# Kernel optimization log

Hardware: AMD Instinct MI355X
Metric: run time of the kernel (lower is better)

The kernel has to match this reference:

```python
import math
import jax
import jax.numpy as jnp
from jax import lax

D_MODEL = 1024
BATCH = 4
SEQ = 8192
DEPTH = 2

GRID_W = 64
CTX_LEN = 256
EPS = 1e-6
SUBLN_EPS = 1e-5

FN_GROUPS = 4
FN_GROUP_DIM = 64
FN_WIDTH = FN_GROUPS * FN_GROUP_DIM

HY_WIDTH = 256
HY_ORDER = 2
HY_SHORT = 3
HY_EMB_BANDS = 16
HY_EMB_DIM = 1 + 2 * HY_EMB_BANDS
HY_FILTER_ORDER = 64
HY_DECAY_TARGET = 1e-2
HY_FAST_DECAY = 0.3
HY_SLOW_DECAY = 1.5

DA_HEADS = 4
DA_QK_DIM = 64
DA_V_DIM = 2 * DA_QK_DIM
DA_WIDTH = DA_HEADS * DA_V_DIM
ROPE_BASE = 10000.0
Q_BLOCK = 128

N_BRANCHES = 3
COL_F = FN_WIDTH
COL_HY = (HY_ORDER + 1) * HY_WIDTH
COL_QK = DA_HEADS * 2 * DA_QK_DIM
COL_V = DA_WIDTH
COL_G = N_BRANCHES * D_MODEL
OFF_F = 0
OFF_HY = OFF_F + COL_F
OFF_Q = OFF_HY + COL_HY
OFF_K = OFF_Q + COL_QK
OFF_V = OFF_K + COL_QK
OFF_G = OFF_V + COL_V
IN_COLS = OFF_G + COL_G

N_EXPERTS = 32
TOP_K = 4
D_EXPERT = 1024
SWIGLU_ALPHA = 1.702
SWIGLU_LIMIT = 7.0
MOE_BLOCK = 256


def rms_norm(x, g, eps=EPS):
    x32 = x.astype(jnp.float32)
    y = x32 * lax.rsqrt(jnp.mean(x32 * x32, axis=-1, keepdims=True) + eps)
    return (y * g.astype(jnp.float32)).astype(x.dtype)


def modulate(h, shift, scale):
    return h * (1 + scale) + shift


def fourier_mix(u):
    b, l, _ = u.shape
    ug = u.astype(jnp.float32).reshape(b, l, FN_GROUPS, FN_GROUP_DIM)
    y = jnp.fft.fftn(ug, axes=(1, 3), norm='ortho').real
    return y.reshape(b, l, FN_WIDTH).astype(u.dtype)


def short_conv(u, w, b):
    l = u.shape[1]
    r = HY_SHORT // 2
    up = jnp.pad(u, ((0, 0), (r, r), (0, 0)))
    return sum(up[:, j:j + l] * w[j] for j in range(HY_SHORT)) + b


def hyena_filter_spectra(l, p):
    t = jnp.linspace(0.0, 1.0, l, dtype=jnp.float32)[:, None]
    ang = (2.0 * math.pi / l) * jnp.arange(l, dtype=jnp.float32)[:, None]
    bands = jnp.linspace(1e-4, HY_EMB_BANDS - 1, HY_EMB_BANDS, dtype=jnp.float32)[None, :]
    emb = jnp.concatenate([t, jnp.cos(bands * ang), -jnp.sin(bands * ang)], axis=-1)
    z = jnp.sin(p['hy_freq1'] * (emb @ p['hy_w1'] + p['hy_b1']))
    z = jnp.sin(p['hy_freq2'] * (z @ p['hy_w2'] + p['hy_b2']))
    h = (z @ p['hy_w3'] + p['hy_b3']).astype(jnp.float32).reshape(l, HY_ORDER, 2, HY_WIDTH)
    deltas = jnp.abs(jnp.linspace(math.log(HY_DECAY_TARGET) / HY_SLOW_DECAY,
                                  math.log(HY_DECAY_TARGET) / HY_FAST_DECAY, HY_WIDTH, dtype=jnp.float32))
    h = h * jnp.exp(-t * deltas)[:, None, None, :]
    h_fwd, h_bwd = h[:, :, 0], h[:, :, 1]
    filt = jnp.concatenate([h_fwd, jnp.zeros((1, HY_ORDER, HY_WIDTH), jnp.float32), h_bwd[1:][::-1]], axis=0)
    filt = filt / jnp.sum(jnp.abs(filt), axis=0, keepdims=True)
    return jnp.fft.rfft(filt, axis=0)


def long_conv(u, spec, bias):
    l = u.shape[1]
    u32 = u.astype(jnp.float32)
    uf = jnp.fft.rfft(u32, n=2 * l, axis=1)
    y = jnp.fft.irfft(uf * spec[None], n=2 * l, axis=1)[:, :l]
    return (y + u32 * bias).astype(u.dtype)


def hyena_mix(z, p, spec):
    z = short_conv(z, p['hy_conv_w'], p['hy_conv_b'])
    v, x1, x2 = jnp.split(z, HY_ORDER + 1, axis=-1)
    y = x1 * long_conv(v, spec[:, 0], p['hy_bias'][0])
    return x2 * long_conv(y, spec[:, 1], p['hy_bias'][1])


def axial_rope_tables(n_lat):
    rows = n_lat // GRID_W
    row = jnp.repeat(jnp.arange(rows), GRID_W)
    col = jnp.tile(jnp.arange(GRID_W), rows)
    pos = jnp.stack([row, col], axis=-1).astype(jnp.float32)
    n_freq = DA_QK_DIM // 4
    inv = ROPE_BASE ** (-jnp.arange(n_freq, dtype=jnp.float32) / n_freq)
    ang = pos[:, :, None] * inv
    return jnp.cos(ang), jnp.sin(ang)


def apply_axial_rope(t, cos, sin):
    tr = t.reshape(t.shape[:-1] + (2, 2, DA_QK_DIM // 4))
    a, b = tr[..., 0, :], tr[..., 1, :]
    c = cos[None, :, None, None]
    s = sin[None, :, None, None]
    out = jnp.stack([a * c - b * s, b * c + a * s], axis=-2)
    return out.reshape(t.shape).astype(t.dtype)


def diff_attend(q, k, v, lam):
    s = jnp.einsum('bqhmd,bkhmd->bhmqk', q, k).astype(jnp.float32) * (DA_QK_DIM ** -0.5)
    pr = jax.nn.softmax(s, axis=-1)
    a = pr[:, :, 0] - lam * pr[:, :, 1]
    return jnp.einsum('bhqk,bkhe->bqhe', a.astype(v.dtype), v)


def latent_diff_attention(q, k_all, v_all, lam):
    b, l = q.shape[:2]
    nb = l // Q_BLOCK
    qb = q.reshape((b, nb, Q_BLOCK) + q.shape[2:]).swapaxes(0, 1)
    o = lax.map(lambda blk: diff_attend(blk, k_all, v_all, lam), qb)
    return o.swapaxes(0, 1).reshape(b, l, DA_HEADS, DA_V_DIM)


def mixer_merge(proj, attn_heads, spec, p, lam_init):
    y_f = fourier_mix(proj[..., OFF_F:OFF_HY]) @ p['w_f']
    y_h = hyena_mix(proj[..., OFF_HY:OFF_Q], p, spec) @ p['w_h']
    o = rms_norm(attn_heads, p['subln_g'], SUBLN_EPS) * (1.0 - lam_init)
    y_a = o.reshape(o.shape[:2] + (DA_WIDTH,)) @ p['w_a']
    g_f, g_h, g_a = jnp.split(jax.nn.sigmoid(proj[..., OFF_G:]), N_BRANCHES, axis=-1)
    return (g_f * y_f + g_h * y_h + g_a * y_a) @ p['w_o']


def swiglu_clamped(u):
    x_glu, x_lin = u[..., ::2], u[..., 1::2]
    x_glu = jnp.minimum(x_glu, SWIGLU_LIMIT)
    x_lin = jnp.clip(x_lin, -SWIGLU_LIMIT, SWIGLU_LIMIT)
    return x_glu * jax.nn.sigmoid(SWIGLU_ALPHA * x_glu) * (x_lin + 1)


def moe_ffn(h, p):
    t_tok, d = h.shape
    logits = (h @ p['w_router'] + p['b_router']).astype(jnp.float32)
    top_v, top_i = lax.top_k(logits, TOP_K)
    gate = jax.nn.softmax(top_v, axis=-1)
    n_assign = t_tok * TOP_K
    flat_e = top_i.reshape(-1)
    order = jnp.argsort(flat_e)
    sorted_e = flat_e[order]
    sorted_tok = order // TOP_K
    sorted_gate = gate.reshape(-1)[order]
    counts = jnp.bincount(flat_e, length=N_EXPERTS)
    padded = (counts + MOE_BLOCK - 1) // MOE_BLOCK * MOE_BLOCK
    start = jnp.cumsum(counts) - counts
    pad_end = jnp.cumsum(padded)
    pad_start = pad_end - padded
    dest = pad_start[sorted_e] + jnp.arange(n_assign) - start[sorted_e]
    n_blocks = -(-n_assign // MOE_BLOCK) + N_EXPERTS
    n_rows = n_blocks * MOE_BLOCK
    row_tok = jnp.full((n_rows,), t_tok, jnp.int32).at[dest].set(sorted_tok.astype(jnp.int32))
    row_gate = jnp.zeros((n_rows,), jnp.float32).at[dest].set(sorted_gate)
    blk_exp = jnp.minimum(jnp.searchsorted(pad_end, jnp.arange(n_blocks) * MOE_BLOCK, side='right'), N_EXPERTS - 1)
    h_pad = jnp.concatenate([h, jnp.zeros((1, d), h.dtype)], axis=0)
    w1, b1, w2, b2 = p['w_e1'], p['b_e1'], p['w_e2'], p['b_e2']

    def expert_block(args):
        tok, e = args
        u = h_pad[tok] @ w1[e] + b1[e]
        return swiglu_clamped(u) @ w2[e] + b2[e]

    y = lax.map(expert_block, (row_tok.reshape(n_blocks, MOE_BLOCK), blk_exp))
    y = y.reshape(n_rows, d) * row_gate[:, None].astype(y.dtype)
    return jax.ops.segment_sum(y, row_tok, num_segments=t_tok + 1)[:t_tok]


def hybrid_layer(l, x, xc, c, c_ctx, p, ctx_out):
    b, n_lat, d = x.shape
    n_ctx = xc.shape[1]
    lam_init = 0.8 - 0.6 * math.exp(-0.3 * l)
    lam = (jnp.exp(jnp.sum(p['lam_q'][0] * p['lam_k'][0]).astype(jnp.float32))
           - jnp.exp(jnp.sum(p['lam_q'][1] * p['lam_k'][1]).astype(jnp.float32)) + lam_init)
    mod = jnp.split((jax.nn.silu(c) @ p['w_mod'] + p['b_mod'])[:, None, :], 6, axis=-1)
    mod_c = jnp.split(jax.nn.silu(c_ctx) @ p['w_mod'] + p['b_mod'], 6, axis=-1)

    h = modulate(rms_norm(x, p['norm1_g']), mod[0], mod[1])
    hc = modulate(rms_norm(xc, p['norm1_g']), mod_c[0], mod_c[1])
    proj = h @ p['w_in']
    if ctx_out:
        proj_c = hc @ p['w_in']
        kv_c = proj_c[..., OFF_K:OFF_G]
    else:
        kv_c = hc @ p['w_in'][:, OFF_K:OFF_G]
    k_c = rms_norm(kv_c[..., :COL_QK].reshape(b, n_ctx, DA_HEADS, 2, DA_QK_DIM), p['k_norm_g'])
    v_c = kv_c[..., COL_QK:].reshape(b, n_ctx, DA_HEADS, DA_V_DIM)

    cos, sin = axial_rope_tables(n_lat)
    q = apply_axial_rope(rms_norm(proj[..., OFF_Q:OFF_K].reshape(b, n_lat, DA_HEADS, 2, DA_QK_DIM), p['q_norm_g']), cos, sin)
    k = apply_axial_rope(rms_norm(proj[..., OFF_K:OFF_V].reshape(b, n_lat, DA_HEADS, 2, DA_QK_DIM), p['k_norm_g']), cos, sin)
    v = proj[..., OFF_V:OFF_G].reshape(b, n_lat, DA_HEADS, DA_V_DIM)
    o = latent_diff_attention(q, jnp.concatenate([k, k_c], axis=1), jnp.concatenate([v, v_c], axis=1), lam)
    x_mixed = x + mod[2] * mixer_merge(proj, o, hyena_filter_spectra(n_lat, p), p, lam_init)
    if ctx_out:
        q_c = rms_norm(proj_c[..., OFF_Q:OFF_K].reshape(b, n_ctx, DA_HEADS, 2, DA_QK_DIM), p['q_norm_g'])
        o_c = diff_attend(q_c, k_c, v_c, lam)
        xc = xc + mod_c[2] * mixer_merge(proj_c, o_c, hyena_filter_spectra(n_ctx, p), p, lam_init)
    x = x_mixed

    h2 = modulate(rms_norm(x, p['norm2_g']), mod[3], mod[4]).reshape(b * n_lat, d)
    if ctx_out:
        h2c = modulate(rms_norm(xc, p['norm2_g']), mod_c[3], mod_c[4]).reshape(b * n_ctx, d)
        y = moe_ffn(jnp.concatenate([h2c, h2], axis=0), p)
        xc = xc + mod_c[5] * y[:b * n_ctx].reshape(b, n_ctx, d)
        y_lat = y[b * n_ctx:]
    else:
        y_lat = moe_ffn(h2, p)
    x = x + mod[5] * y_lat.reshape(b, n_lat, d)
    return x, xc


def setup_inputs(seed: int = 0) -> dict:
    key = jax.random.key(seed)
    ks = jax.random.split(key, 35)
    D = D_MODEL
# ... rest of the reference not shown
```

## Files before the change

kernel.hip:

```cpp
#include <hip/hip_runtime.h>
#include <hip/hip_cooperative_groups.h>
#include <cstdio>
namespace cg = cooperative_groups;

#define DI __device__ __forceinline__
typedef unsigned short u16;
typedef __attribute__((ext_vector_type(8))) short bf16x8;
typedef __attribute__((ext_vector_type(4))) short s16x4;
typedef __attribute__((ext_vector_type(16))) float f32x16;
typedef __bf16 bf2_t __attribute__((ext_vector_type(2)));
typedef float fl2_t __attribute__((ext_vector_type(2)));
#define MFMA16(a, b, c) __builtin_amdgcn_mfma_f32_32x32x16_bf16((a), (b), (c), 0, 0, 0)

constexpr int NT = 512;
constexpr int LDS_BYTES = 160 * 1024;
constexpr int NB = 4, L = 8192, D = 1024, T = NB * L, LC = 256, TC = NB * LC, TA = T + TC;
constexpr int NC = 5632, OFF_HY = 256, OFF_Q = 1024, OFF_V = 2048, OFF_G = 2560;
constexpr int LK = L + LC;
constexpr int NR = TA * 4 + 32 * 256;
constexpr float LOG2E = 1.4426950408889634f;

constexpr size_t WL_WIN = 0;
constexpr size_t WL_WF = WL_WIN + (size_t)NC * D * 2;
constexpr size_t WL_WH = WL_WF + (size_t)D * 256 * 2;
// ... 336 lines not shown
          }
        }
      }
      float tot = block_sum(o == 0 ? lsum0 : lsum1, red);
      float inv = 1.f / tot;
      if (lat) {
        fft_lds<16384, false>(s);
        float2* dst = (float2*)(p.ws + O_SPEC) + ((size_t)(l * 2 + o) * 256 + c) * 16384;
#pragma unroll 8
        for (int i = tid; i < 16384; i += NT) { float2 v = s[phys(i)]; dst[i] = make_float2(v.x * inv, v.y * inv); }
      } else {
        float* dst = (float*)(p.ws + O_FILTC) + (size_t)(o * 256 + c) * 512;
        dst[tid] = s[phys(tid)].x * inv;
      }
    }
  }
  __syncthreads();
}

DI void norm_mod_store(const float (&xv)[16], const float* g, const float* shift, const float* scale, u16* Hb, int row, int lane) {
  float ss = 0.f;
#pragma unroll
  for (int i = 0; i < 16; ++i) ss += xv[i] * xv[i];
  ss = wave_sum(ss);
  float rinv = rsqrtf(ss * (1.f / 1024.f) + 1e-6f);
#pragma unroll
  for (int i = 0; i < 4; ++i) {
    int c = (i * 64 + lane) * 4;
    float4 gv = *(const float4*)(g + c), sh = *(const float4*)(shift + c), sc = *(const float4*)(scale + c);
    float h0 = xv[4 * i] * rinv * gv.x * (1.f + sc.x) + sh.x;
    float h1 = xv[4 * i + 1] * rinv * gv.y * (1.f + sc.y) + sh.y;
    float h2 = xv[4 * i + 2] * rinv * gv.z * (1.f + sc.z) + sh.z;
    float h3 = xv[4 * i + 3] * rinv * gv.w * (1.f + sc.w) + sh.w;
    *(uint2*)(Hb + boff(row, c, 1024)) = make_uint2(pack2(h0, h1), pack2(h2, h3));
  }
}

DI void norm1_layer0(const P& p) {
  const int lane = otid() & 63, gw = blockIdx.x * (NT / 64) + (otid() >> 6), nw = gridDim.x * (NT / 64);
  const float* MOD = (const float*)(p.ws + O_MOD);
  u16* H = (u16*)(p.ws + O_H);
  for (int row = gw; row < TA; row += nw) {
    const float* xr = row < T ? p.in[I_X] + (size_t)row * D : p.in[I_CTX] + (size_t)(row - T) * D;
    int mr = row < T ? (row >> 13) : 4;
    float xv[16];
#pragma unroll
    for (int i = 0; i < 4; ++i) { float4 v = *(const float4*)(xr + (i * 64 + lane) * 4); xv[4 * i] = v.x; xv[4 * i + 1] = v.y; xv[4 * i + 2] = v.z; xv[4 * i + 3] = v.w; }
    norm_mod_store(xv, p.in[I_N1G], MOD + mr * 6144, MOD + mr * 6144 + 1024, H, row, lane);
  }
}

constexpr int G_AST = 144;
constexpr int G_ABYTES = 256 * G_AST, G_BBYTES = 128 * G_AST, G_STAGE = G_ABYTES + G_BBYTES;

#define G_LOADR(S, ko) do { S##0 = *(const uint4*)(a0p + (ko)); S##1 = *(const uint4*)(a1p + (ko)); S##2 = *(const uint4*)(a2p + (ko)); \
    S##3 = *(const uint4*)(a3p + (ko)); S##4 = *(const uint4*)(b0p + (ko)); S##5 = *(const uint4*)(b1p + (ko)); } while (0)
#define G_STORER(S, nb) do { *(uint4*)((nb) + wofs) = S##0; *(uint4*)((nb) + wofs + 64 * G_AST) = S##1; *(uint4*)((nb) + wofs + 128 * G_AST) = S##2; \
    *(uint4*)((nb) + wofs + 192 * G_AST) = S##3; *(uint4*)((nb) + G_ABYTES + wofs) = S##4; *(uint4*)((nb) + G_ABYTES + wofs + 64 * G_AST) = S##5; } while (0)

DI void gemm_compute(f32x16 (&acc)[2][2], const unsigned char* As, const unsigned char* Bs) {
  bf16x8 a0 = *(const bf16x8*)(As), a1 = *(const bf16x8*)(As + 32 * G_AST);
  bf16x8 b0 = *(const bf16x8*)(Bs), b1 = *(const bf16x8*)(Bs + 32 * G_AST);
#pragma unroll
  for (int ks = 0; ks < 4; ++ks) {
    bf16x8 na0 = a0, na1 = a1, nb0 = b0, nb1 = b1;
    if (ks < 3) {
      na0 = *(const bf16x8*)(As + (ks + 1) * 32); na1 = *(const bf16x8*)(As + 32 * G_AST + (ks + 1) * 32);
      nb0 = *(const bf16x8*)(Bs + (ks + 1) * 32); nb1 = *(const bf16x8*)(Bs + 32 * G_AST + (ks + 1) * 32);
    }
    acc[0][0] = MFMA16(a0, b0, acc[0][0]);
    acc[0][1] = MFMA16(a0, b1, acc[0][1]);
    acc[1][0] = MFMA16(a1, b0, acc[1][0]);
    acc[1][1] = MFMA16(a1, b1, acc[1][1]);
    a0 = na0; a1 = na1; b0 = nb0; b1 = nb1;
  }
}

DI void gemm_main(f32x16 (&acc)[2][2], const u16* const (&ap)[4], const u16* const (&bp)[2], int K, unsigned char* lds) {
  const int tid = otid(), lane = tid & 63, w = tid >> 6, r = lane & 31, hh = lane >> 5;
  const int wm = w >> 1, wn = w & 1;
  const int wofs = (tid >> 3) * G_AST + (tid & 7) * 16;
  const u16* a0p = ap[0]; const u16* a1p = ap[1]; const u16* a2p = ap[2]; const u16* a3p = ap[3];
  const u16* b0p = bp[0]; const u16* b1p = bp[1];
  uint4 P0, P1, P2, P3, P4, P5;
  const int nk = K >> 6;
  const bool late = w >= 4;
  G_LOADR(P, 0);
  G_STORER(P, lds);
  if (late && nk > 1) G_LOADR(P, 64);
  __syncthreads();
  const unsigned char* As0 = lds + (wm * 64 + r) * G_AST + hh * 16;
  const unsigned char* Bs0 = lds + G_ABYTES + (wn * 64 + r) * G_AST + hh * 16;
  if (!late) {
    for (int kt = 0; kt < nk; ++kt) {
      const bool more = kt + 1 < nk;
      if (more) G_LOADR(P, (kt + 1) * 64);
      __builtin_amdgcn_sched_barrier(0);
      gemm_compute(acc, As0 + (kt & 1) * G_STAGE, Bs0 + (kt & 1) * G_STAGE);
      __builtin_amdgcn_sched_barrier(0);
      if (more) G_STORER(P, lds + ((kt + 1) & 1) * G_STAGE);
      __syncthreads();
    }
  } else {
    for (int kt = 0; kt < nk; ++kt) {
      if (kt + 1 < nk) G_STORER(P, lds + ((kt + 1) & 1) * G_STAGE);
      __builtin_amdgcn_sched_barrier(0);
      if (kt + 2 < nk) G_LOADR(P, (kt + 2) * 64);
      __builtin_amdgcn_sched_barrier(0);
      gemm_compute(acc, As0 + (kt & 1) * G_STAGE, Bs0 + (kt & 1) * G_STAGE);
      __syncthreads();
    }
  }
}

DI void acc_zero(f32x16 (&acc)[2][2]) {
#pragma unroll
  for (int a = 0; a < 2; ++a)
#pragma unroll
    for (int b = 0; b < 2; ++b)
#pragma unroll
      for (int i = 0; i < 16; ++i) acc[a][b][i] = 0.f;
}

constexpr int G2_ABYTES = 256 * G_AST, G2_STAGE = 2 * G2_ABYTES;
#define G2_LOADR(kt_) do { const size_t ko = (size_t)(kt_) * 16384; R0 = *(const uint4*)(a0p + ko); R1 = *(const uint4*)(a1p + ko); R2 = *(const uint4*)(a2p + ko); R3 = *(const uint4*)(a3p + ko); \
    R4 = *(const uint4*)(b0p + ko); R5 = *(const uint4*)(b0p + 4096 + ko); R6 = *(const uint4*)(b0p + 8192 + ko); R7 = *(const uint4*)(b0p + 12288 + ko); } while (0)
#define G2_STORER(nb) do { *(uint4*)((nb) + wofs) = R0; *(uint4*)((nb) + wofs + 64 * G_AST) = R1; *(uint4*)((nb) + wofs + 128 * G_AST) = R2; *(uint4*)((nb) + wofs + 192 * G_AST) = R3; \
    *(uint4*)((nb) + G2_ABYTES + wofs) = R4; *(uint4*)((nb) + G2_ABYTES + wofs + 64 * G_AST) = R5; *(uint4*)((nb) + G2_ABYTES + wofs + 128 * G_AST) = R6; \
    *(uint4*)((nb) + G2_ABYTES + wofs + 192 * G_AST) = R7; } while (0)

template <bool TR>
DI void gemm256_compute(f32x16 (&acc)[4][2], const unsigned char* As, const unsigned char* Bs) {
  __builtin_amdgcn_s_setprio(2);
  bf16x8 b0 = *(const bf16x8*)(Bs), b1 = *(const bf16x8*)(Bs + 32 * G_AST);
  bf16x8 a0 = *(const bf16x8*)(As), a1 = *(const bf16x8*)(As + 32 * G_AST), a2 = *(const bf16x8*)(As + 64 * G_AST), a3 = *(const bf16x8*)(As + 96 * G_AST);
#pragma unroll
  for (int ks = 0; ks < 4; ++ks) {
    bf16x8 nb0 = b0, nb1 = b1, na0 = a0, na1 = a1, na2 = a2, na3 = a3;
    if (ks < 3) {
      nb0 = *(const bf16x8*)(Bs + (ks + 1) * 32); nb1 = *(const bf16x8*)(Bs + 32 * G_AST + (ks + 1) * 32);
      na0 = *(const bf16x8*)(As + (ks + 1) * 32); na1 = *(const bf16x8*)(As + 32 * G_AST + (ks + 1) * 32);
      na2 = *(const bf16x8*)(As + 64 * G_AST + (ks + 1) * 32); na3 = *(const bf16x8*)(As + 96 * G_AST + (ks + 1) * 32);
    }
    if (TR) {
      acc[0][0] = MFMA16(b0, a0, acc[0][0]); acc[0][1] = MFMA16(b1, a0, acc[0][1]);
      acc[1][0] = MFMA16(b0, a1, acc[1][0]); acc[1][1] = MFMA16(b1, a1, acc[1][1]);
      acc[2][0] = MFMA16(b0, a2, acc[2][0]); acc[2][1] = MFMA16(b1, a2, acc[2][1]);
      acc[3][0] = MFMA16(b0, a3, acc[3][0]); acc[3][1] = MFMA16(b1, a3, acc[3][1]);
    } else {
      acc[0][0] = MFMA16(a0, b0, acc[0][0]); acc[0][1] = MFMA16(a0, b1, acc[0][1]);
      acc[1][0] = MFMA16(a1, b0, acc[1][0]); acc[1][1] = MFMA16(a1, b1, acc[1][1]);
      acc[2][0] = MFMA16(a2, b0, acc[2][0]); acc[2][1] = MFMA16(a2, b1, acc[2][1]);
      acc[3][0] = MFMA16(a3, b0, acc[3][0]); acc[3][1] = MFMA16(a3, b1, acc[3][1]);
    }
    if (ks < 3) {
      __builtin_amdgcn_sched_group_barrier(0x100, 6, 0);
      __builtin_amdgcn_sched_group_barrier(0x008, 8, 0);
    }
    b0 = nb0; b1 = nb1; a0 = na0; a1 = na1; a2 = na2; a3 = na3;
  }
  __builtin_amdgcn_s_setprio(0);
}

template <bool TR = false>
DI void gemm256(f32x16 (&acc)[4][2], const u16* const (&ap)[4], const u16* b0p, int K, unsigned char* lds) {
  const int tid = otid(), lane = tid & 63, w = tid >> 6, r = lane & 31, hh = lane >> 5;
  const int wm = w >> 2, wn = w & 3;
  const int wofs = (tid >> 3) * G_AST + (tid & 7) * 16;
  const u16* a0p = ap[0]; const u16* a1p = ap[1]; const u16* a2p = ap[2]; const u16* a3p = ap[3];
  uint4 R0, R1, R2, R3, R4, R5, R6, R7;
  const int nk = K >> 6;
  const bool late = w >= 4;
  G2_LOADR(0);
  G2_STORER(lds);
  if (late && nk > 1) G2_LOADR(1);
  __syncthreads();
  const unsigned char* As0 = lds + (wm * 128 + r) * G_AST + hh * 16;
  const unsigned char* Bs0 = lds + G2_ABYTES + (wn * 64 + r) * G_AST + hh * 16;
  if (!late) {
    for (int kt = 0; kt < nk; ++kt) {
      const bool more = kt + 1 < nk;
      if (more) G2_LOADR(kt + 1);
      __builtin_amdgcn_sched_barrier(0);
      gemm256_compute<TR>(acc, As0 + (kt & 1) * G2_STAGE, Bs0 + (kt & 1) * G2_STAGE);
      __builtin_amdgcn_sched_barrier(0);
      if (more) G2_STORER(lds + ((kt + 1) & 1) * G2_STAGE);
      __syncthreads();
    }
  } else {
    for (int kt = 0; kt < nk; ++kt) {
      if (kt + 1 < nk) G2_STORER(lds + ((kt + 1) & 1) * G2_STAGE);
      __builtin_amdgcn_sched_barrier(0);
      if (kt + 2 < nk) G2_LOADR(kt + 2);
      __builtin_amdgcn_sched_barrier(0);
// ... 233 lines not shown
DI float ztval(const u16* ZT, int b, int n, int col) { return bf2f(ZT[((size_t)b * 1024 + OFF_HY + col) * L + n]); }

DI void hyena_lat_item(const P& p, int l, int c, int bp, unsigned char* lds) {
  const int tid = otid();
  const u16* PROJ = (const u16*)(p.ws + O_PROJ);
  float2* s = (float2*)lds;
  float2* scr = (float2*)(p.ws + O_HYSCR) + (size_t)blockIdx.x * 4 * 8192;
  const u16* ZT = (const u16*)(p.ws + O_ZT);
  const float* cw = p.in[I_HCW] + l * 3 * 768; const float* cb = p.in[I_HCB] + l * 768;
  float w[3][3], bs[3];
#pragma unroll
  for (int k = 0; k < 3; ++k) { bs[k] = cb[k * 256 + c];
#pragma unroll
    for (int j = 0; j < 3; ++j) w[k][j] = cw[j * 768 + k * 256 + c]; }
  const size_t rb0 = (size_t)(2 * bp) * L, rb1 = rb0 + L;
  __syncthreads();
#pragma unroll 1
  for (int ch = 0; ch < 2; ++ch) {
    const int n0 = ch * 4096 + tid * 8;
    float o[3][2][8];
#pragma unroll
    for (int k = 0; k < 3; ++k)
#pragma unroll
      for (int bq = 0; bq < 2; ++bq) {
        const u16* zr = ZT + ((size_t)(2 * bp + bq) * 1024 + OFF_HY + k * 256 + c) * L;
        uint4 v = *(const uint4*)(zr + n0);
        float x[10];
        x[0] = n0 > 0 ? bf2f(zr[n0 - 1]) : 0.f;
        x[9] = n0 + 8 < L ? bf2f(zr[n0 + 8]) : 0.f;
        x[1] = lo16(v.x); x[2] = hi16(v.x); x[3] = lo16(v.y); x[4] = hi16(v.y); x[5] = lo16(v.z); x[6] = hi16(v.z); x[7] = lo16(v.w); x[8] = hi16(v.w);
#pragma unroll
        for (int e = 0; e < 8; ++e) o[k][bq][e] = bs[k] + w[k][0] * x[e] + w[k][1] * x[e + 1] + w[k][2] * x[e + 2];
      }
#pragma unroll
    for (int e = 0; e < 8; ++e) {
      int n = n0 + e;
      s[phys(n)] = make_float2(o[0][0][e], o[0][1][e]);
      s[phys(n + L)] = make_float2(0.f, 0.f);
      scr[n] = make_float2(o[0][0][e], o[0][1][e]);
      scr[8192 + n] = make_float2(o[1][0][e], o[1][1][e]);
      scr[16384 + n] = make_float2(o[2][0][e], o[2][1][e]);
    }
  }
  const float invN = 1.f / 16384.f;
  for (int ord = 0; ord < 2; ++ord) {
    fft_lds<16384, false>(s);
    const float2* H = (const float2*)(p.ws + O_SPEC) + ((size_t)(l * 2 + ord) * 256 + c) * 16384;
#pragma unroll 8
    for (int i = tid; i < 16384; i += NT) { s[phys(i)] = cmul(s[phys(i)], H[i]); }
    fft_lds<16384, true>(s);
    const float bias = p.in[I_HBIAS][l * 512 + ord * 256 + c];
    if (ord == 0) {
      float2 y1v[16];
#pragma unroll
      for (int i = 0; i < 16; ++i) {
        int n = (i >> 3) * 4096 + tid * 8 + (i & 7);
        float2 cv = s[phys(n)], v = scr[n], x1 = scr[8192 + n];
        y1v[i] = make_float2(x1.x * (cv.x * invN + v.x * bias), x1.y * (cv.y * invN + v.y * bias));
        scr[24576 + n] = y1v[i];
      }
      __syncthreads();
#pragma unroll
      for (int i = 0; i < 16; ++i) { int n = (i >> 3) * 4096 + tid * 8 + (i & 7); s[phys(n)] = y1v[i]; s[phys(n + L)] = make_float2(0.f, 0.f); }
    } else {
      u16* HYT = (u16*)(p.ws + O_HYT);
#pragma unroll
      for (int ch = 0; ch < 2; ++ch) {
        float r0[8], r1[8];
#pragma unroll
        for (int e = 0; e < 8; ++e) {
          int n = ch * 4096 + tid * 8 + e;
          float2 cv = s[phys(n)], y1 = scr[24576 + n], x2 = scr[16384 + n];
          r0[e] = x2.x * (cv.x * invN + y1.x * bias);
          r1[e] = x2.y * (cv.y * invN + y1.y * bias);
        }
        *(uint4*)(HYT + ((size_t)(2 * bp) * 256 + c) * L + ch * 4096 + tid * 8) = make_uint4(pack2(r0[0], r0[1]), pack2(r0[2], r0[3]), pack2(r0[4], r0[5]), pack2(r0[6], r0[7]));
        *(uint4*)(HYT + ((size_t)(2 * bp + 1) * 256 + c) * L + ch * 4096 + tid * 8) = make_uint4(pack2(r1[0], r1[1]), pack2(r1[2], r1[3]), pack2(r1[4], r1[5]), pack2(r1[6], r1[7]));
      }
    }
  }
  __syncthreads();
}

DI void fourier_lat_item(const P& p, int b, int g, int m, unsigned char* lds) {
  const int tid = otid();
  const u16* PROJ = (const u16*)(p.ws + O_PROJ);
  float2* s = (float2*)lds;
  float2* tw = (float2*)(lds + 17408 * 8);
  __syncthreads();
  if (tid < 64) { float f = (float)tid * (1.f / 64.f); tw[tid] = make_float2(cos_t(f), -sin_t(f)); }
  __syncthreads();
  {
    const u16* ZT = (const u16*)(p.ws + O_ZT) + ((size_t)b * 1024 + g * 64) * L + tid * 8;
    float re[16], im[16];
#pragma unroll
    for (int i = 0; i < 16; ++i) { re[i] = 0.f; im[i] = 0.f; }
#pragma unroll 8
    for (int j = 0; j < 64; ++j) {
      float2 t = tw[(m * j) & 63];
#pragma unroll
      for (int c = 0; c < 2; ++c) {
        uint4 v = *(const uint4*)(ZT + (size_t)j * L + c * 4096);
        float x[8] = {lo16(v.x), hi16(v.x), lo16(v.y), hi16(v.y), lo16(v.z), hi16(v.z), lo16(v.w), hi16(v.w)};
#pragma unroll
        for (int e = 0; e < 8; ++e) { re[c * 8 + e] += x[e] * t.x; im[c * 8 + e] += x[e] * t.y; }
      }
    }
#pragma unroll
    for (int i = 0; i < 16; ++i) s[phys((i >> 3) * 4096 + tid * 8 + (i & 7))] = make_float2(re[i], im[i]);
  }
  fft_lds<8192, false>(s);
  u16* FMT = (u16*)(p.ws + O_FMT) + ((size_t)b * 256 + g * 64) * L;
  const float sc = 0.0013810679320049757f;
  const bool mirror = (m >= 1 && m <= 31);
#pragma unroll
  for (int ch = 0; ch < 2; ++ch) {
    const int k0 = ch * 4096 + tid * 8;
    float v[8], vm[8];
#pragma unroll
    for (int e = 0; e < 8; ++e) {
      int k = k0 + e;
      v[e] = s[phys((int)(__brev((unsigned)k) >> 19))].x * sc;
      vm[e] = s[phys((int)(__brev((unsigned)((L - k) & (L - 1))) >> 19))].x * sc;
    }
    *(uint4*)(FMT + (size_t)m * L + k0) = make_uint4(pack2(v[0], v[1]), pack2(v[2], v[3]), pack2(v[4], v[5]), pack2(v[6], v[7]));
    if (mirror) *(uint4*)(FMT + (size_t)(64 - m) * L + k0) = make_uint4(pack2(vm[0], vm[1]), pack2(vm[2], vm[3]), pack2(vm[4], vm[5]), pack2(vm[6], vm[7]));
  }
  __syncthreads();
}

DI void transpose_job(const P& p, int job, unsigned char* lds) {
  const int tid = otid();
  const int which = job >> 9, b = (job >> 7) & 3, nt = job & 127;
  const u16* src = (const u16*)(p.ws + (which ? O_HYT : O_FMT)) + (size_t)b * 256 * L + nt * 64;
  u16* dst = (u16*)(p.ws + (which ? O_HY : O_FM)) + ((size_t)b * L + nt * 64) * 256;
  u16* sm = (u16*)lds;
  __syncthreads();
  {
    const int c = tid >> 1, half = tid & 1;
    const uint4* sp = (const uint4*)(src + (size_t)c * L + half * 32);
#pragma unroll
    for (int q = 0; q < 4; ++q) {
      uint4 v = sp[q];
      unsigned wds[4] = {v.x, v.y, v.z, v.w};
#pragma unroll
      for (int e = 0; e < 4; ++e) {
        int n = half * 32 + q * 8 + 2 * e;
        sm[n * 264 + c] = (u16)(wds[e] & 0xffffu);
        sm[(n + 1) * 264 + c] = (u16)(wds[e] >> 16);
      }
    }
  }
  __syncthreads();
#pragma unroll
  for (int i = 0; i < 4; ++i) {
    int id = tid + NT * i, n = id >> 5, cc = id & 31;
    uint4 v = *(const uint4*)(sm + n * 264 + cc * 8);
    *(uint4*)(dst + (size_t)n * 256 + cc * 8) = v;
  }
}

DI void fourier_ctx_item(const P& p, int b, int g, int mc, unsigned char* lds) {
  const int tid = otid();
  const u16* PROJ = (const u16*)(p.ws + O_PROJ);
  float* u = (float*)lds;
  float2* ab = (float2*)(lds + 256 * 65 * 4);
  float2* tw64 = ab + 256 * 16;
  float2* tw256 = tw64 + 64;
  __syncthreads();
  if (tid < 64) { float f = (float)tid * (1.f / 64.f); tw64[tid] = make_float2(cos_t(f), -sin_t(f)); }
  if (tid < 256) { float f = (float)tid * (1.f / 256.f); tw256[tid] = make_float2(cos_t(f), -sin_t(f)); }
  for (int i = tid; i < 256 * 64; i += NT) { int n = i >> 6, j = i & 63; u[n * 65 + j] = bf2f(PROJ[(size_t)(T + b * LC + n) * NC + g * 64 + j]); }
  __syncthreads();
  for (int i = tid; i < 256 * 16; i += NT) {
    int n = i >> 4, mm = i & 15, m = mc * 16 + mm;
    float re = 0.f, im = 0.f;
    for (int j = 0; j < 64; ++j) { float2 t = tw64[(m * j) & 63]; float x = u[n * 65 + j]; re += x * t.x; im += x * t.y; }
    ab[n * 16 + mm] = make_float2(re, im);
  }
  __syncthreads();
  u16* FM = (u16*)(p.ws + O_FM);
  for (int i = tid; i < 256 * 16; i += NT) {
    int k = i >> 4, mm = i & 15;
    float y = 0.f;
    for (int n = 0; n < 256; ++n) { float2 t = tw256[(k * n) & 255]; float2 z = ab[n * 16 + mm]; y += z.x * t.x - z.y * t.y; }
    FM[(size_t)(T + b * LC + k) * 256 + g * 64 + mc * 16 + mm] = f2bf(y * (1.f / 128.f));
  }
  __syncthreads();
}

DI void hyena_ctx_item(const P& p, int l, int c, unsigned char* lds) {
  const int tid = otid();
  const u16* PROJ = (const u16*)(p.ws + O_PROJ);
  float* f0 = (float*)lds; float* f1 = f0 + 512; float* sv = f1 + 512;
  const float* FC = (const float*)(p.ws + O_FILTC);
  __syncthreads();
  f0[tid] = FC[(size_t)(0 * 256 + c) * 512 + tid];
  f1[tid] = FC[(size_t)(1 * 256 + c) * 512 + tid];
  const float* cw = p.in[I_HCW] + l * 3 * 768; const float* cb = p.in[I_HCB] + l * 768;
  const float bias0 = p.in[I_HBIAS][l * 512 + c], bias1 = p.in[I_HBIAS][l * 512 + 256 + c];
  const int bb = tid >> 8, t = tid & 255;
  u16* HY = (u16*)(p.ws + O_HY);
  for (int pass = 0; pass < 2; ++pass) {
    int b = pass * 2 + bb;
    size_t rb = (size_t)T + b * LC;
    float o[3];
#pragma unroll
    for (int k = 0; k < 3; ++k) {
      int col = k * 256 + c; float a = cb[col];
#pragma unroll
// ... 75 lines not shown
    }
    __builtin_amdgcn_sched_barrier(0);
ATT_KT_PRAGMA
    for (int kt = 0; kt < 2; ++kt) {
      {
        const unsigned char* kb = st + (kt * 32 + r) * G_AST + hh * 16;
        const unsigned char* vb = st + 2 * AT_KB + r * G_AST + (kt * 32 + 8 * hh) * 2;
        f32x16 S0, S1;
#pragma unroll
        for (int i = 0; i < 16; ++i) { S0[i] = 0.f; S1[i] = 0.f; }
        bf16x8 k0 = *(const bf16x8*)(kb), k1 = *(const bf16x8*)(kb + 32), k2 = *(const bf16x8*)(kb + 64), k3 = *(const bf16x8*)(kb + 96);
        bf16x8 q0 = *(const bf16x8*)(qrd), q1 = *(const bf16x8*)(qrd + 32), q2 = *(const bf16x8*)(qrd + 64), q3 = *(const bf16x8*)(qrd + 96);
        __builtin_amdgcn_sched_barrier(0);
        S0 = MFMA16(k0, q0, S0); S0 = MFMA16(k1, q1, S0); S0 = MFMA16(k2, q2, S0); S0 = MFMA16(k3, q3, S0);
        __builtin_amdgcn_sched_barrier(0);
        k0 = *(const bf16x8*)(kb + AT_KB); k1 = *(const bf16x8*)(kb + AT_KB + 32);
        q0 = *(const bf16x8*)(qrd + 32 * G_AST); q1 = *(const bf16x8*)(qrd + 32 * G_AST + 32);
        S1 = MFMA16(k0, q0, S1); S1 = MFMA16(k1, q1, S1);
        k0 = *(const bf16x8*)(kb + AT_KB + 64); k1 = *(const bf16x8*)(kb + AT_KB + 96);
        q0 = *(const bf16x8*)(qrd + 32 * G_AST + 64); q1 = *(const bf16x8*)(qrd + 32 * G_AST + 96);
        S1 = MFMA16(k0, q0, S1); S1 = MFMA16(k1, q1, S1);
        float ls0 = 0.f;
#pragma unroll
        for (int i = 0; i < 16; ++i) { S0[i] = __builtin_amdgcn_exp2f(S0[i]); ls0 += S0[i]; }
        lsum[0] += ls0;
        bf16x8 pa0 = __builtin_bit_cast(bf16x8, make_uint4(pack2(S0[0], S0[1]), pack2(S0[2], S0[3]), pack2(S0[4], S0[5]), pack2(S0[6], S0[7])));
        bf16x8 pb0 = __builtin_bit_cast(bf16x8, make_uint4(pack2(S0[8], S0[9]), pack2(S0[10], S0[11]), pack2(S0[12], S0[13]), pack2(S0[14], S0[15])));
        __builtin_amdgcn_sched_barrier(0);
        bf16x8 v0 = *(const bf16x8*)(vb), v1 = *(const bf16x8*)(vb + 32 * G_AST), v2 = *(const bf16x8*)(vb + 64 * G_AST), v3 = *(const bf16x8*)(vb + 96 * G_AST);
        O[0][0] = MFMA16(v0, pa0, O[0][0]); O[0][1] = MFMA16(v1, pa0, O[0][1]); O[0][2] = MFMA16(v2, pa0, O[0][2]); O[0][3] = MFMA16(v3, pa0, O[0][3]);
        float ls1 = 0.f;
#pragma unroll
        for (int i = 0; i < 16; ++i) { S1[i] = __builtin_amdgcn_exp2f(S1[i]); ls1 += S1[i]; }
        lsum[1] += ls1;
        bf16x8 pa1 = __builtin_bit_cast(bf16x8, make_uint4(pack2(S1[0], S1[1]), pack2(S1[2], S1[3]), pack2(S1[4], S1[5]), pack2(S1[6], S1[7])));
        bf16x8 pb1 = __builtin_bit_cast(bf16x8, make_uint4(pack2(S1[8], S1[9]), pack2(S1[10], S1[11]), pack2(S1[12], S1[13]), pack2(S1[14], S1[15])));
        __builtin_amdgcn_sched_barrier(0);
        bf16x8 w0 = *(const bf16x8*)(vb + 32), w1 = *(const bf16x8*)(vb + 32 * G_AST + 32), w2 = *(const bf16x8*)(vb + 64 * G_AST + 32), w3 = *(const bf16x8*)(vb + 96 * G_AST + 32);
        O[0][0] = MFMA16(w0, pb0, O[0][0]); O[0][1] = MFMA16(w1, pb0, O[0][1]); O[0][2] = MFMA16(w2, pb0, O[0][2]); O[0][3] = MFMA16(w3, pb0, O[0][3]);
        O[1][0] = MFMA16(v0, pa1, O[1][0]); O[1][1] = MFMA16(v1, pa1, O[1][1]); O[1][2] = MFMA16(v2, pa1, O[1][2]); O[1][3] = MFMA16(v3, pa1, O[1][3]);
        O[1][0] = MFMA16(w0, pb1, O[1][0]); O[1][1] = MFMA16(w1, pb1, O[1][1]); O[1][2] = MFMA16(w2, pb1, O[1][2]); O[1][3] = MFMA16(w3, pb1, O[1][3]);
        ATT_SB;
      }
    }
    if (more) {
      const int tid3 = otid();
      const int kw = (tid3 >> 3) * G_AST + (tid3 & 7) * 16;
      unsigned char* nb = lds + ((t + 1) & 1) * AT_STAGE;
      *(uint4*)(nb + kw) = rk0; *(uint4*)(nb + AT_KB + kw) = rk1;
      *(uint4*)(nb + 2 * AT_KB + kw) = rv0; *(uint4*)(nb + 2 * AT_KB + 64 * G_AST + kw) = rv1;
    }
    __syncthreads();
  }
  float l0 = lsum[0] + shx(lsum[0], 32), l1 = lsum[1] + shx(lsum[1], 32);
  float i0 = 1.f / l0, i1 = lam / l1;
  float ssq = 0.f;
#pragma unroll
  for (int vt = 0; vt < 4; ++vt)
#pragma unroll
    for (int i = 0; i < 16; ++i) { float o = O[0][vt][i] * i0 - O[1][vt][i] * i1; O[0][vt][i] = o; ssq += o * o; }
  ssq += shx(ssq, 32);
  float rn = rsqrtf(ssq * (1.f / 128.f) + 1e-5f) * (1.f - lam_init);
  const float* sg = p.in[I_SUBG] + l * 128;
  u16* OO = (u16*)(p.ws + O_O) + (size_t)(out_row0 + w * 32 + r) * 512 + h * 128;
#pragma unroll
  for (int vt = 0; vt < 4; ++vt)
#pragma unroll
    for (int g4 = 0; g4 < 4; ++g4) {
      int e0 = 32 * vt + 8 * g4 + 4 * hh;
      float4 gv = *(const float4*)(sg + e0);
      *(uint2*)(OO + e0) = make_uint2(pack2(O[0][vt][4 * g4] * rn * gv.x, O[0][vt][4 * g4 + 1] * rn * gv.y),
                                      pack2(O[0][vt][4 * g4 + 2] * rn * gv.z, O[0][vt][4 * g4 + 3] * rn * gv.w));
    }
}

DI void attn_phase(const P& p, int l, unsigned char* lds) {
  const int lane = otid() & 63;
  float s0 = p.in[I_LAMQ][l * 128 + lane] * p.in[I_LAMK][l * 128 + lane];
  float s1 = p.in[I_LAMQ][l * 128 + 64 + lane] * p.in[I_LAMK][l * 128 + 64 + lane];
  s0 = wave_sum(s0); s1 = wave_sum(s1);
  const float lam_init = lam_init_of(l);
  const float lam = __expf(s0) - __expf(s1) + lam_init;
  const int n_lat = NB * 4 * (L / 256), n_ctx = (l == 0) ? NB * 4 : 0, n_att = n_lat + n_ctx;
  const int n_hy = 512, n_fm = 16 * 33, n_fc = (l == 0) ? 64 : 0, n_hc = (l == 0) ? 256 : 0;
  const int total = n_att + n_hy + n_fm + n_fc + n_hc;
  for (int it = blockIdx.x; it < total; it += gridDim.x) {
    int k = it;
    if (k < n_att) {
      int b, h, qpos0, key0, nkeys, orow;
      if (k < n_lat) { int qb = k & 31, bh = k >> 5; b = bh >> 2; h = bh & 3; qpos0 = qb * 256; key0 = 0; nkeys = LK; orow = b * L + qb * 256; }
      else { int bh = k - n_lat; b = bh >> 2; h = bh & 3; qpos0 = L; key0 = L; nkeys = LC; orow = T + b * LC; }
      attn_item(p, l, b, h, qpos0, key0, nkeys, orow, lds, lam, lam_init);
      continue;
    }
    k -= n_att;
    if (k < n_hy) { hyena_lat_item(p, l, k >> 1, k & 1, lds); continue; }
    k -= n_hy;
    if (k < n_fm) { int bg = k / 33; fourier_lat_item(p, bg >> 2, bg & 3, k % 33, lds); continue; }
    k -= n_fm;
    if (k < n_fc) { fourier_ctx_item(p, k >> 4, (k >> 2) & 3, k & 3, lds); continue; }
    k -= n_fc;
    hyena_ctx_item(p, l, k, lds);
  }
}

DI void transpose_phase(const P& p, unsigned char* lds) {
  for (int it = blockIdx.x; it < 1024; it += gridDim.x) transpose_job(p, it, lds);
}

DI void merge_phase(const P& p, int l, int rows, unsigned char* lds) {
  u16* MG = (u16*)(p.ws + O_MERGED);
  const unsigned char* WL = p.ws + O_WT + l * WL_SIZE;
  const int tid = otid(), lane = tid & 63, w = tid >> 6, r = lane & 31, hh = lane >> 5, wm = w >> 1, wn = w & 1;
  for_tiles(rows / 256, D / 128, [&](int tm_, int tn_) {
    int m0 = tm_ * 256, n0 = tn_ * 128;
    f32x16 tot[2][2]; acc_zero(tot);
#pragma unroll 1
    for (int br = 0; br < 3; ++br) {
      const u16* A = (const u16*)(p.ws + (br == 0 ? O_FM : br == 1 ? O_HY : O_O));
      const int K = br == 2 ? 512 : 256;
      const u16* Wt = (const u16*)(WL + (br == 0 ? WL_WF : br == 1 ? WL_WH : WL_WA));
      const u16* ap[4]; const u16* bp[2];
      set_ap(ap, A, K, m0); set_bp(bp, Wt, K, n0);
      f32x16 acc[2][2]; acc_zero(acc);
      gemm_main(acc, ap, bp, K, lds);
      size_t fb = ((((size_t)tm_ * 8 + tn_) * 8 + w) * 16) * 64 + lane;
      asm volatile("" : "+v"(fb));
      const u16* gf = (const u16*)(p.ws + O_GF) + (size_t)br * TA * 1024;
#pragma unroll
      for (int mt = 0; mt < 2; ++mt)
#pragma unroll
        for (int nt = 0; nt < 2; ++nt)
#pragma unroll
          for (int g4 = 0; g4 < 4; ++g4) {
            uint2 gv = *(const uint2*)(gf + (fb + (size_t)(((mt * 2 + nt) * 4 + g4) * 64)) * 4);
            tot[mt][nt][4 * g4] += lo16(gv.x) * acc[mt][nt][4 * g4];
            tot[mt][nt][4 * g4 + 1] += hi16(gv.x) * acc[mt][nt][4 * g4 + 1];
            tot[mt][nt][4 * g4 + 2] += lo16(gv.y) * acc[mt][nt][4 * g4 + 2];
            tot[mt][nt][4 * g4 + 3] += hi16(gv.y) * acc[mt][nt][4 * g4 + 3];
          }
    }
    u16* pm = MG + (size_t)(m0 + wm * 64 + 4 * hh) * D + n0 + wn * 64 + r;
#pragma unroll
    for (int mt = 0; mt < 2; ++mt)
#pragma unroll
      for (int nt = 0; nt < 2; ++nt)
#pragma unroll
        for (int i = 0; i < 16; ++i)
          pm[(size_t)(mt * 32 + 8 * (i >> 2) + (i & 3)) * D + nt * 32] = f2bf(tot[mt][nt][i]);
  });
}

DI void wo_phase(const P& p, int l, int rows, unsigned char* lds) {
  const u16* MG = (const u16*)(p.ws + O_MERGED);
  const u16* Wt = (const u16*)(p.ws + O_WT + l * WL_SIZE + WL_WO);
  float* XA = (float*)(p.ws + O_XA);
  const float* MOD = (const float*)(p.ws + O_MOD) + l * 5 * 6144;
  const int lane = otid() & 63, w = otid() >> 6, r = lane & 31, hh = lane >> 5, wm = w >> 1, wn = w & 1;
  for_tiles(rows / 256, D / 128, [&](int tm_, int tn_) {
    int m0 = tm_ * 256, n0 = tn_ * 128;
    const u16* ap[4]; const u16* bp[2];
    set_ap(ap, MG, D, m0); set_bp(bp, Wt, D, n0);
    f32x16 acc[2][2]; acc_zero(acc);
    gemm_main(acc, ap, bp, D, lds);
#pragma unroll
    for (int mt = 0; mt < 2; ++mt)
#pragma unroll
      for (int nt = 0; nt < 2; ++nt)
#pragma unroll
        for (int i = 0; i < 16; ++i) {
          int row = m0 + wm * 64 + mt * 32 + crow(i, hh), col = n0 + wn * 64 + nt * 32 + r;
          float xin;
          if (l == 0) xin = row < T ? p.in[I_X][(size_t)row * D + col] : p.in[I_CTX][(size_t)(row - T) * D + col];
          else xin = XA[(size_t)row * D + col];
          int mr = row < T ? (row >> 13) : 4;
          XA[(size_t)row * D + col] = xin + MOD[mr * 6144 + 2 * 1024 + col] * acc[mt][nt][i];
        }
  });
}

DI void router_phase(const P& p, int l, int ntok, unsigned char* lds) {
// ... 380 lines not shown
```

Measured before the change: 7.909 ms.

## Pair Fourier columns per item via real-input symmetry and simplify GEMM double-buffer pipeline

Each Fourier work item now processes two DFT rows m and m+1 together and uses conjugate symmetry of the real transform to write mirrored columns. Row m=0 packs the DC and Nyquist rows into one complex FFT and separates them with even/odd symmetric extraction. This cuts the Fourier item count from 528 to 256 and removes redundant FFTs, at the cost of twice the LDS and register use per item. Separately, the GEMM main loop drops its split early/late warp schedule for a unified two-stage loop with two register prefetch sets, which assumes an even number of K tiles.

```diff
diff --git a/kernel.hip b/kernel.hip
--- a/kernel.hip
+++ b/kernel.hip
@@ -442,34 +442,27 @@
   const int wofs = (tid >> 3) * G_AST + (tid & 7) * 16;
   const u16* a0p = ap[0]; const u16* a1p = ap[1]; const u16* a2p = ap[2]; const u16* a3p = ap[3];
   const u16* b0p = bp[0]; const u16* b1p = bp[1];
-  uint4 P0, P1, P2, P3, P4, P5;
-  const int nk = K >> 6;
-  const bool late = w >= 4;
+  uint4 P0, P1, P2, P3, P4, P5, Q0, Q1, Q2, Q3, Q4, Q5;
   G_LOADR(P, 0);
+  G_LOADR(Q, 64);
   G_STORER(P, lds);
-  if (late && nk > 1) G_LOADR(P, 64);
   __syncthreads();
   const unsigned char* As0 = lds + (wm * 64 + r) * G_AST + hh * 16;
   const unsigned char* Bs0 = lds + G_ABYTES + (wn * 64 + r) * G_AST + hh * 16;
-  if (!late) {
-    for (int kt = 0; kt < nk; ++kt) {
-      const bool more = kt + 1 < nk;
-      if (more) G_LOADR(P, (kt + 1) * 64);
-      __builtin_amdgcn_sched_barrier(0);
-      gemm_compute(acc, As0 + (kt & 1) * G_STAGE, Bs0 + (kt & 1) * G_STAGE);
-      __builtin_amdgcn_sched_barrier(0);
-      if (more) G_STORER(P, lds + ((kt + 1) & 1) * G_STAGE);
-      __syncthreads();
-    }
-  } else {
-    for (int kt = 0; kt < nk; ++kt) {
-      if (kt + 1 < nk) G_STORER(P, lds + ((kt + 1) & 1) * G_STAGE);
-      __builtin_amdgcn_sched_barrier(0);
-      if (kt + 2 < nk) G_LOADR(P, (kt + 2) * 64);
-      __builtin_amdgcn_sched_barrier(0);
-      gemm_compute(acc, As0 + (kt & 1) * G_STAGE, Bs0 + (kt & 1) * G_STAGE);
-      __syncthreads();
-    }
+  const int nk = K >> 6;
+  for (int kt = 0; kt < nk; kt += 2) {
+    if (kt + 2 < nk) G_LOADR(P, (kt + 2) * 64);
+    __builtin_amdgcn_sched_barrier(0);
+    gemm_compute(acc, As0, Bs0);
+    __builtin_amdgcn_sched_barrier(0);
+    G_STORER(Q, lds + G_STAGE);
+    __syncthreads();
+    if (kt + 3 < nk) G_LOADR(Q, (kt + 3) * 64);
+    __builtin_amdgcn_sched_barrier(0);
+    gemm_compute(acc, As0 + G_STAGE, Bs0 + G_STAGE);
+    __builtin_amdgcn_sched_barrier(0);
+    if (kt + 2 < nk) G_STORER(P, lds);
+    __syncthreads();
   }
 }
 
@@ -869,50 +862,68 @@
   __syncthreads();
 }
 
-DI void fourier_lat_item(const P& p, int b, int g, int m, unsigned char* lds) {
+DI void fourier_out(const float2* s, u16* FMT, int m, int tid) {
+  const float sc = 0.0013810679320049757f;
+  const int col2 = (m == 0) ? 32 : 64 - m;
+#pragma unroll
+  for (int ch = 0; ch < 2; ++ch) {
+    const int k0 = ch * 4096 + tid * 8;
+    float v[8], vm[8];
+#pragma unroll
+    for (int e = 0; e < 8; ++e) {
+      int k = k0 + e;
+      float2 zp = s[phys((int)(__brev((unsigned)k) >> 19))];
+      float2 zn = s[phys((int)(__brev((unsigned)((L - k) & (L - 1))) >> 19))];
+      if (m == 0) { v[e] = 0.5f * (zp.x + zn.x) * sc; vm[e] = 0.5f * (zp.y + zn.y) * sc; }
+      else { v[e] = zp.x * sc; vm[e] = zn.x * sc; }
+    }
+    *(uint4*)(FMT + (size_t)m * L + k0) = make_uint4(pack2(v[0], v[1]), pack2(v[2], v[3]), pack2(v[4], v[5]), pack2(v[6], v[7]));
+    *(uint4*)(FMT + (size_t)col2 * L + k0) = make_uint4(pack2(vm[0], vm[1]), pack2(vm[2], vm[3]), pack2(vm[4], vm[5]), pack2(vm[6], vm[7]));
+  }
+}
+
+DI void fourier_lat_item(const P& p, int b, int g, int mp, unsigned char* lds) {
   const int tid = otid();
-  const u16* PROJ = (const u16*)(p.ws + O_PROJ);
-  float2* s = (float2*)lds;
-  float2* tw = (float2*)(lds + 17408 * 8);
+  const int m0 = 2 * mp, m1 = m0 + 1;
+  float2* s0 = (float2*)lds;
+  float2* s1 = s0 + 8704;
+  float2* tw = (float2*)(lds + 2 * 8704 * 8);
   __syncthreads();
   if (tid < 64) { float f = (float)tid * (1.f / 64.f); tw[tid] = make_float2(cos_t(f), -sin_t(f)); }
   __syncthreads();
   {
     const u16* ZT = (const u16*)(p.ws + O_ZT) + ((size_t)b * 1024 + g * 64) * L + tid * 8;
-    float re[16], im[16];
-#pragma unroll
-    for (int i = 0; i < 16; ++i) { re[i] = 0.f; im[i] = 0.f; }
-#pragma unroll 8
+    float re0[16], im0[16], re1[16], im1[16];
+#pragma unroll
+    for (int i = 0; i < 16; ++i) { re0[i] = 0.f; im0[i] = 0.f; re1[i] = 0.f; im1[i] = 0.f; }
+#pragma unroll 4
     for (int j = 0; j < 64; ++j) {
-      float2 t = tw[(m * j) & 63];
+      float2 t0 = tw[(m0 * j) & 63];
+      if (m0 == 0) t0 = make_float2(1.f, (j & 1) ? -1.f : 1.f);
+      const float2 t1 = tw[(m1 * j) & 63];
 #pragma unroll
       for (int c = 0; c < 2; ++c) {
         uint4 v = *(const uint4*)(ZT + (size_t)j * L + c * 4096);
         float x[8] = {lo16(v.x), hi16(v.x), lo16(v.y), hi16(v.y), lo16(v.z), hi16(v.z), lo16(v.w), hi16(v.w)};
 #pragma unroll
-        for (int e = 0; e < 8; ++e) { re[c * 8 + e] += x[e] * t.x; im[c * 8 + e] += x[e] * t.y; }
-      }
-    }
-#pragma unroll
-    for (int i = 0; i < 16; ++i) s[phys((i >> 3) * 4096 + tid * 8 + (i & 7))] = make_float2(re[i], im[i]);
-  }
-  fft_lds<8192, false>(s);
+        for (int e = 0; e < 8; ++e) {
+          re0[c * 8 + e] += x[e] * t0.x; im0[c * 8 + e] += x[e] * t0.y;
+          re1[c * 8 + e] += x[e] * t1.x; im1[c * 8 + e] += x[e] * t1.y;
+        }
+      }
+    }
+#pragma unroll
+    for (int i = 0; i < 16; ++i) {
+      const int n = (i >> 3) * 4096 + tid * 8 + (i & 7);
+      s0[phys(n)] = make_float2(re0[i], im0[i]);
+      s1[phys(n)] = make_float2(re1[i], im1[i]);
+    }
+  }
+  fft_lds<8192, false>(s0);
+  fft_lds<8192, false>(s1);
   u16* FMT = (u16*)(p.ws + O_FMT) + ((size_t)b * 256 + g * 64) * L;
-  const float sc = 0.0013810679320049757f;
-  const bool mirror = (m >= 1 && m <= 31);
-#pragma unroll
-  for (int ch = 0; ch < 2; ++ch) {
-    const int k0 = ch * 4096 + tid * 8;
-    float v[8], vm[8];
-#pragma unroll
-    for (int e = 0; e < 8; ++e) {
-      int k = k0 + e;
-      v[e] = s[phys((int)(__brev((unsigned)k) >> 19))].x * sc;
-      vm[e] = s[phys((int)(__brev((unsigned)((L - k) & (L - 1))) >> 19))].x * sc;
-    }
-    *(uint4*)(FMT + (size_t)m * L + k0) = make_uint4(pack2(v[0], v[1]), pack2(v[2], v[3]), pack2(v[4], v[5]), pack2(v[6], v[7]));
-    if (mirror) *(uint4*)(FMT + (size_t)(64 - m) * L + k0) = make_uint4(pack2(vm[0], vm[1]), pack2(vm[2], vm[3]), pack2(vm[4], vm[5]), pack2(vm[6], vm[7]));
-  }
+  fourier_out(s0, FMT, m0, tid);
+  fourier_out(s1, FMT, m1, tid);
   __syncthreads();
 }
 
@@ -1154,7 +1165,7 @@
   const float lam_init = lam_init_of(l);
   const float lam = __expf(s0) - __expf(s1) + lam_init;
   const int n_lat = NB * 4 * (L / 256), n_ctx = (l == 0) ? NB * 4 : 0, n_att = n_lat + n_ctx;
-  const int n_hy = 512, n_fm = 16 * 33, n_fc = (l == 0) ? 64 : 0, n_hc = (l == 0) ? 256 : 0;
+  const int n_hy = 512, n_fm = 16 * 16, n_fc = (l == 0) ? 64 : 0, n_hc = (l == 0) ? 256 : 0;
   const int total = n_att + n_hy + n_fm + n_fc + n_hc;
   for (int it = blockIdx.x; it < total; it += gridDim.x) {
     int k = it;
@@ -1168,7 +1179,7 @@
     k -= n_att;
     if (k < n_hy) { hyena_lat_item(p, l, k >> 1, k & 1, lds); continue; }
     k -= n_hy;
-    if (k < n_fm) { int bg = k / 33; fourier_lat_item(p, bg >> 2, bg & 3, k % 33, lds); continue; }
+    if (k < n_fm) { fourier_lat_item(p, k >> 6, (k >> 4) & 3, k & 15, lds); continue; }
     k -= n_fm;
     if (k < n_fc) { fourier_ctx_item(p, k >> 4, (k >> 2) & 3, k & 3, lds); continue; }
     k -= n_fc;
```

Measured after the change: 7.813 ms. Within noise of the previous version (-1.2%).
